# Optimization experiments

Measured on AMD Instinct MI355X. Metric: run time of the kernel, lower is better.

## Reference

```python
"""Hybrid streaming-encoder trunk: YOCO-style dual path with a short gated convolution mixer (self path) followed by multi-head latent attention layers that all read one shared compressed K/V (cross path).

Inputs:
  x          (BATCH, SEQ, D_MODEL) float32 residual stream
  positions  (BATCH, SEQ) int32 absolute frame positions (stream offset + index), used by rotary
  plus all learned parameters (see setup_inputs).
Output: (BATCH, SEQ, D_MODEL) float32.

All mixing is chunk-causal with CHUNK = 64: causal width-3 convolutions (left padded) and a block-causal chunk mask in attention.
"""
import jax, jax.numpy as jnp
from jax import lax

D_MODEL = 1024
BATCH = 8
SEQ = 2048
DEPTH = 2

CHUNK = 64
Q_BLOCK = 128
N_A = DEPTH // 2
N_B = DEPTH - N_A
CONV_W = 3
N_HEADS = 8
QK_NOPE = 128
QK_ROPE = 64
V_HEAD = 128
Q_LORA = 384
KV_LORA = 256
D_FF = 2816
ROPE_THETA = 10000.0
EPS = 1e-6
NEG_INF = -1e30
MAX_POS_OFFSET = 8192


def rms_norm(x, g):
    xf = x.astype(jnp.float32)
    y = xf * lax.rsqrt(jnp.mean(xf * xf, axis=-1, keepdims=True) + EPS)
    return (y * g.astype(jnp.float32)).astype(x.dtype)


def causal_dwconv(x, w):
    s = x.shape[1]
    xp = jnp.pad(x, ((0, 0), (CONV_W - 1, 0), (0, 0)))
    y = xp[:, 0:s, :] * w[0]
    for j in range(1, CONV_W):
        y = y + xp[:, j:j + s, :] * w[j]
    return y


def rope(x, positions):
    half = QK_ROPE // 2
    inv_freq = 1.0 / (ROPE_THETA ** (jnp.arange(half, dtype=jnp.float32) / half))
    ang = positions.astype(jnp.float32)[..., None] * inv_freq
    cos, sin = jnp.cos(ang), jnp.sin(ang)
    if x.ndim == 4:
        cos, sin = cos[:, :, None, :], sin[:, :, None, :]
    x1 = x[..., :half].astype(jnp.float32)
    x2 = x[..., half:].astype(jnp.float32)
    out = jnp.concatenate([x1 * cos - x2 * sin, x2 * cos + x1 * sin], axis=-1)
    return out.astype(x.dtype)


def short_conv_mixer(h, w_in, conv_w, w_out):
    b_gate, c_gate, u = jnp.split(h @ w_in, 3, axis=-1)
    return (b_gate * causal_dwconv(c_gate * u, conv_w)) @ w_out


def conv_ffn(h, w_up, conv_w, conv_b, w_down):
    g, v = jnp.split(h @ w_up, 2, axis=-1)
    g = causal_dwconv(g, conv_w) + conv_b
    return (jax.nn.silu(g) * v) @ w_down


def shared_kv(h, kv_in_norm, w_dkv, kv_latent_norm, w_kr, w_uk, w_uv, positions):
    b, s, _ = h.shape
    hn = rms_norm(h, kv_in_norm)
    c_kv = rms_norm(hn @ w_dkv, kv_latent_norm)
    k_rope = rope(hn @ w_kr, positions)
    k_nope = (c_kv @ w_uk).reshape(b, s, N_HEADS, QK_NOPE)
    v = (c_kv @ w_uv).reshape(b, s, N_HEADS, V_HEAD)
    return k_nope, k_rope, v


def mla_attention(h, w_dq, q_latent_norm, w_uq, w_o, k_nope, k_rope, v, positions):
    b, s, _ = h.shape
    c_q = rms_norm(h @ w_dq, q_latent_norm)
    q = (c_q @ w_uq).reshape(b, s, N_HEADS, QK_NOPE + QK_ROPE)
    q_nope = q[..., :QK_NOPE]
    q_rope = rope(q[..., QK_NOPE:], positions)
    scale = (QK_NOPE + QK_ROPE) ** -0.5
    nb = s // Q_BLOCK
    qn_blocks = q_nope.reshape(b, nb, Q_BLOCK, N_HEADS, QK_NOPE).transpose(1, 0, 2, 3, 4)
    qr_blocks = q_rope.reshape(b, nb, Q_BLOCK, N_HEADS, QK_ROPE).transpose(1, 0, 2, 3, 4)
    key_chunk = jnp.arange(s) // CHUNK

    def attend_block(args):
        qn, qr, blk = args
        sc = (jnp.einsum('bqhd,bkhd->bhqk', qn, k_nope)
              + jnp.einsum('bqhr,bkr->bhqk', qr, k_rope)).astype(jnp.float32) * scale
        q_chunk = (blk * Q_BLOCK + jnp.arange(Q_BLOCK)) // CHUNK
        mask = key_chunk[None, :] <= q_chunk[:, None]
        sc = jnp.where(mask[None, None], sc, NEG_INF)
        p = jax.nn.softmax(sc, axis=-1).astype(v.dtype)
        return jnp.einsum('bhqk,bkhd->bqhd', p, v)

    o = lax.map(attend_block, (qn_blocks, qr_blocks, jnp.arange(nb)))
    o = o.transpose(1, 0, 2, 3, 4).reshape(b, s, N_HEADS * V_HEAD)
    return o @ w_o


def setup_inputs(seed: int = 0) -> dict:
    key = jax.random.key(seed)
    ks = jax.random.split(key, 32)
    f32 = jnp.float32
    resid = (2 * DEPTH) ** -0.5

    def w(k, shape, fan_in, extra=1.0):
        return jax.random.normal(k, shape, f32) * (fan_in ** -0.5) * extra

    def gain(k, shape):
        return 1.0 + 0.02 * jax.random.normal(k, shape, f32)

    x = jax.random.normal(ks[0], (BATCH, SEQ, D_MODEL), f32)
    offsets = jax.random.randint(ks[1], (BATCH, 1), 0, MAX_POS_OFFSET, dtype=jnp.int32)
    positions = offsets + jnp.arange(SEQ, dtype=jnp.int32)[None, :]
    return {
        'x': x,
        'positions': positions,
        'attn_norm': gain(ks[2], (DEPTH, D_MODEL)),
        'ffn_norm': gain(ks[3], (DEPTH, D_MODEL)),
        'final_norm': gain(ks[4], (D_MODEL,)),
        'sc_w_in': w(ks[5], (N_A, D_MODEL, 3 * D_MODEL), D_MODEL),
        'sc_conv_w': w(ks[6], (N_A, CONV_W, D_MODEL), CONV_W),
        'sc_w_out': w(ks[7], (N_A, D_MODEL, D_MODEL), D_MODEL, resid),
        'kv_in_norm': gain(ks[8], (D_MODEL,)),
        'w_dkv': w(ks[9], (D_MODEL, KV_LORA), D_MODEL),
        'kv_latent_norm': gain(ks[10], (KV_LORA,)),
        'w_kr': w(ks[11], (D_MODEL, QK_ROPE), D_MODEL),
        'w_uk': w(ks[12], (KV_LORA, N_HEADS * QK_NOPE), KV_LORA),
        'w_uv': w(ks[13], (KV_LORA, N_HEADS * V_HEAD), KV_LORA),
        'w_dq': w(ks[14], (N_B, D_MODEL, Q_LORA), D_MODEL),
        'q_latent_norm': gain(ks[15], (N_B, Q_LORA)),
        'w_uq': w(ks[16], (N_B, Q_LORA, N_HEADS * (QK_NOPE + QK_ROPE)), Q_LORA),
        'w_o': w(ks[17], (N_B, N_HEADS * V_HEAD, D_MODEL), N_HEADS * V_HEAD, resid),
        'ffn_w_up': w(ks[18], (DEPTH, D_MODEL, 2 * D_FF), D_MODEL),
        'ffn_conv_w': w(ks[19], (DEPTH, CONV_W, D_FF), CONV_W),
        'ffn_conv_b': 0.02 * jax.random.normal(ks[20], (DEPTH, D_FF), f32),
        'ffn_w_down': w(ks[21], (DEPTH, D_FF, D_MODEL), D_FF, resid),
    }


def reference(x, positions, attn_norm, ffn_norm, final_norm, sc_w_in, sc_conv_w, sc_w_out,
              kv_in_norm, w_dkv, kv_latent_norm, w_kr, w_uk, w_uv,
              w_dq, q_latent_norm, w_uq, w_o,
              ffn_w_up, ffn_conv_w, ffn_conv_b, ffn_w_down):
    h = x
    kv = None
    for layer in range(DEPTH):
        hn = rms_norm(h, attn_norm[layer])
        if layer < N_A:
            h = h + short_conv_mixer(hn, sc_w_in[layer], sc_conv_w[layer], sc_w_out[layer])
        else:
            i = layer - N_A
            k_nope, k_rope, v = kv
            h = h + mla_attention(hn, w_dq[i], q_latent_norm[i], w_uq[i], w_o[i],
                                  k_nope, k_rope, v, positions)
        h = h + conv_ffn(rms_norm(h, ffn_norm[layer]), ffn_w_up[layer], ffn_conv_w[layer],
                         ffn_conv_b[layer], ffn_w_down[layer])
        if layer == N_A - 1:
            kv = shared_kv(h, kv_in_norm, w_dkv, kv_latent_norm, w_kr, w_uk, w_uv, positions)
    return rms_norm(h, final_norm)
```

## Files before the change

kernel.hip:

```cpp
#include <hip/hip_runtime.h>
#include <hip/hip_cooperative_groups.h>
#include <cstdio>
#include <cstdint>
namespace pg8 {
#define PG8_LAS __attribute__((address_space(3)))
typedef unsigned short bf16_t;
typedef short bf16x8 __attribute__((ext_vector_type(8)));
typedef float f32x4 __attribute__((ext_vector_type(4)));
typedef unsigned u32x4 __attribute__((ext_vector_type(4)));
constexpr int BM = 256, BK = 64, HALF = 128, HTB = HALF * BK * 2  , STAGE_BYTES = 8 * HTB, NXCD = 8, WGM = 8;

__host__ __device__ __forceinline__ int lds_byte(int r, int c) { const int st = (r >> 4) * 2 + (c >> 5), rr = r & 15, cc = c & 31, ob = rr * 64 + cc * 2; return st * 1024 + (ob ^ (((ob >> 9) & 1) << 5)); }
__host__ __device__ __forceinline__ void stage_rc(int b, int& R, int& C) { const int st = b / 1024, sb = b % 1024, swz = sb ^ (((sb >> 9) & 1) << 5); R = (st >> 1) * 16 + swz / 64; C = (st & 1) * 32 + (swz % 64) / 2; }
__host__ __device__ __forceinline__ int perm32(int rho) { const int n = rho >> 4, i = rho & 15; return 8 * (i >> 2) + 4 * n + (i & 3); }

struct Unit { int pm, pn; };
struct Gemm { const bf16_t* A; const bf16_t* Bt; int M, N, K; };

struct StaticOrder {
    int nM, nN, nwg, G, c;
    __host__ __device__ void init(int M, int N, int G_, int c_) { nM = M / BM; nN = N / BM; nwg = nM * nN; G = G_; c = c_; }
    __host__ __device__ bool next(int i, Unit& u) const {
        const long L = (long)i * G + c; if (L >= nwg) return false;
        int wgid = (int)L; { const int q = nwg / NXCD, r = nwg % NXCD, xcd = wgid % NXCD, off = wgid / NXCD; wgid = (xcd < r ? xcd * (q + 1) : r * (q + 1) + (xcd - r) * q) + off; }
// ... 15 lines not shown
    static constexpr bool PERM = true, AFTER_DRAIN = false;
    bf16_t* O0; bf16_t* O1; int split_cols; int ldc; const float* ssq;
    __device__ __forceinline__ void operator()(const f32x4 (&acc)[2][2][4][2], const Unit& u, int wr, int wc, int fr, int fq) const {
        const int row0 = u.pm * BM + wr * 64 + fr; int colt = u.pn * BM; bf16_t* base = O0;
        if (colt >= split_cols) { base = O1; colt -= split_cols; }
        const int col0 = colt + wc * 32 + 8 * fq;
#pragma unroll
        for (int ai = 0; ai < 2; ++ai)
#pragma unroll
            for (int m = 0; m < 4; ++m) { const int row = row0 + ai * HALF + m * 16; const float sc = ssq ? row_rstd(ssq, row) : 1.f;
                bf16_t* rowp = base + (size_t)row * ldc + col0;
#pragma unroll
                for (int bj = 0; bj < 2; ++bj) { const f32x4 v0 = acc[ai][bj][m][0] * sc, v1 = acc[ai][bj][m][1] * sc;
                    u32x4 w; w.x = cvt_pk_bf16(v0[0], v0[1]); w.y = cvt_pk_bf16(v0[2], v0[3]); w.z = cvt_pk_bf16(v1[0], v1[1]); w.w = cvt_pk_bf16(v1[2], v1[3]);
                    *(u32x4*)(rowp + bj * HALF) = w; } }
    }
};
struct EpiF32S {
    static constexpr bool PERM = false, AFTER_DRAIN = false;
    float* O; int ldc; const float* ssq;
    __device__ __forceinline__ void operator()(const f32x4 (&acc)[2][2][4][2], const Unit& u, int wr, int wc, int fr, int fq) const {
        const int row0 = u.pm * BM + wr * 64 + fr; const int col0 = u.pn * BM + wc * 32 + 4 * fq;
#pragma unroll
        for (int ai = 0; ai < 2; ++ai)
#pragma unroll
            for (int m = 0; m < 4; ++m) { const int row = row0 + ai * HALF + m * 16; const float sc = row_rstd(ssq, row);
                float* rowp = O + (size_t)row * ldc + col0;
#pragma unroll
                for (int bj = 0; bj < 2; ++bj)
#pragma unroll
                    for (int n = 0; n < 2; ++n) *(f32x4*)(rowp + bj * HALF + n * 16) = acc[ai][bj][m][n] * sc; }
    }
};
struct EpiRes {
    static constexpr bool PERM = false, AFTER_DRAIN = false;
    const float* base; float* out; bf16_t* hb; float* ssq; int ldc;
    __device__ __forceinline__ void operator()(const f32x4 (&acc)[2][2][4][2], const Unit& u, int wr, int wc, int fr, int fq) const {
        typedef unsigned u32x2v __attribute__((ext_vector_type(2)));
        const int row0 = u.pm * BM + wr * 64 + fr; const int col0 = u.pn * BM + wc * 32 + 4 * fq;
#pragma unroll
        for (int ai = 0; ai < 2; ++ai)
#pragma unroll
            for (int m = 0; m < 4; ++m) { const int row = row0 + ai * HALF + m * 16; const size_t off = (size_t)row * ldc + col0; float s = 0.f;
#pragma unroll
                for (int bj = 0; bj < 2; ++bj)
#pragma unroll
                    for (int n = 0; n < 2; ++n) { const f32x4 h = *(const f32x4*)(base + off + bj * HALF + n * 16) + acc[ai][bj][m][n];
                        *(f32x4*)(out + off + bj * HALF + n * 16) = h;
                        u32x2v w; w.x = cvt_pk_bf16(h[0], h[1]); w.y = cvt_pk_bf16(h[2], h[3]); *(u32x2v*)(hb + off + bj * HALF + n * 16) = w;
                        s += (h[0] * h[0] + h[1] * h[1]) + (h[2] * h[2] + h[3] * h[3]); }
                s += __shfl_xor(s, 16); s += __shfl_xor(s, 32);
                if (fq == 0) ssq[(size_t)row * 16 + u.pn * 4 + wc] = s;
                asm volatile("" ::: "memory"); }
    }
};
template <class Epi, class Sched, bool ALIGN_EPI = false, bool SP2 = false>
__device__ __forceinline__ void gemm_phase(PG8_LAS unsigned char* lds, const Gemm g, const Sched& S, const Epi& E) {
    int tid_ = threadIdx.x; asm volatile("" : "+v"(tid_));
    const int tid = tid_, wid = __builtin_amdgcn_readfirstlane(tid >> 6), lane = tid & 63, wr = wid >> 2, wc = wid & 3, fr = lane & 15, fq = lane >> 4;
    const int K = g.K, nt = K / BK;
    unsigned voffA[2], voffB[2];
#pragma unroll
    for (int i = 0; i < 2; ++i) { int R, C; stage_rc(tid * 16 + i * 8192, R, C); const int Rb = Epi::PERM ? ((R & ~31) + perm32(R & 31)) : R;
        voffA[i] = (unsigned)(R * K + C) * 2u; voffB[i] = (unsigned)(Rb * K + C) * 2u; }
    const size_t kstep = (size_t)(BK * 2);
    const size_t hstep = (size_t)HALF * K * 2;
    const size_t tstep = 2 * hstep;
    const unsigned ldsw = (unsigned)wid * 1024u;
    const int aoff = lds_byte(wr * 64 + fr, fq * 8), boff = lds_byte(wc * 32 + fr, fq * 8);
#define PG8_SA(b, h) (((b) * 2 + (h)) * HTB)
#define PG8_SB(b, h) ((4 + (b) * 2 + (h)) * HTB)
#define PG8_STAGE(bufoff, gbase, voff) do { _Pragma("unroll") for (int _i = 0; _i < 2; ++_i) \
        __builtin_amdgcn_global_load_lds((const unsigned*)((const char*)(gbase) + (voff)[_i]), (PG8_LAS unsigned*)(lds + (bufoff) + ldsw + _i * 8192), 16, 0, 0); } while (0)
#define PG8_LDA(dst, b, h) do { _Pragma("unroll") for (int m = 0; m < 4; ++m) _Pragma("unroll") for (int k = 0; k < 2; ++k) dst[m][k] = *(const PG8_LAS bf16x8*)(lds + PG8_SA(b, h) + aoff + m * 2048 + k * 1024); } while (0)
#define PG8_LDB(dst, b, h) do { _Pragma("unroll") for (int n = 0; n < 2; ++n) _Pragma("unroll") for (int k = 0; k < 2; ++k) dst[n][k] = *(const PG8_LAS bf16x8*)(lds + PG8_SB(b, h) + boff + n * 2048 + k * 1024); } while (0)
#define PG8_MMA(ai, bj, At, Bt) do { __builtin_amdgcn_s_setprio(1); _Pragma("unroll") for (int m = 0; m < 4; ++m) _Pragma("unroll") for (int n = 0; n < 2; ++n) _Pragma("unroll") for (int k = 0; k < 2; ++k) \
        acc[ai][bj][m][n] = __builtin_amdgcn_mfma_f32_16x16x32_bf16(Bt[n][k], At[m][k], acc[ai][bj][m][n], 0, 0, 0); __builtin_amdgcn_s_setprio(0); } while (0)
#define PG8_WAIT_V(n) asm volatile("s_waitcnt vmcnt(" #n ")" ::: "memory")
#define PG8_WAIT_L(n) asm volatile("s_waitcnt lgkmcnt(" #n ")" ::: "memory")
#define PG8_BAR __builtin_amdgcn_s_barrier()
#define PG8_SCHED __builtin_amdgcn_sched_barrier(0)
    Unit cur, nxt; int ui = 0;
    if (!S.next(0, cur)) return;
    f32x4 acc[2][2][4][2];
#pragma unroll
    for (int a = 0; a < 2; ++a)
#pragma unroll
        for (int b = 0; b < 2; ++b)
#pragma unroll
            for (int m = 0; m < 4; ++m)
#pragma unroll
                for (int n = 0; n < 2; ++n) acc[a][b][m][n] = (f32x4){0.f, 0.f, 0.f, 0.f};
    bf16x8 At[4][2], B0[2][2], B1[2][2];
    const char* cA = (const char*)g.A + (size_t)cur.pm * tstep; const char* cB = (const char*)g.Bt + (size_t)cur.pn * tstep;
    S.a_ready(cur);
    if constexpr (SP2) {
        PG8_STAGE(PG8_SB(0, 0), cB, voffB); PG8_STAGE(PG8_SB(0, 1), cB + hstep, voffB); PG8_STAGE(PG8_SA(0, 0), cA, voffA); PG8_STAGE(PG8_SA(0, 1), cA + hstep, voffA);
        if (wr == 1) PG8_BAR;
        PG8_WAIT_V(2); PG8_BAR;
        PG8_STAGE(PG8_SB(1, 0), cB + kstep, voffB); PG8_STAGE(PG8_SA(1, 0), cA + kstep, voffA); PG8_STAGE(PG8_SB(1, 1), cB + hstep + kstep, voffB);
        PG8_WAIT_V(6); PG8_BAR;
    } else {
        PG8_STAGE(PG8_SB(0, 0), cB, voffB); PG8_STAGE(PG8_SA(0, 0), cA, voffA); PG8_STAGE(PG8_SB(0, 1), cB + hstep, voffB); PG8_STAGE(PG8_SA(0, 1), cA + hstep, voffA);
        if (wr == 1) PG8_BAR;
        PG8_WAIT_V(4); PG8_BAR;
        PG8_STAGE(PG8_SB(1, 0), cB + kstep, voffB); PG8_STAGE(PG8_SA(1, 0), cA + kstep, voffA); PG8_STAGE(PG8_SB(1, 1), cB + hstep + kstep, voffB);
// ... 213 lines not shown
  if (hi == 0) li_l[r32] = l_reg; asm volatile("s_waitcnt lgkmcnt(0)" ::: "memory");
  float rli[16];
#pragma unroll
  for (int r = 0; r < 16; ++r) rli[r] = __builtin_amdgcn_rcpf(li_l[crow(r, hi)]);
  unsigned short* Ow = O + (rowbase + q0 + wid * 32) * 1024 + h * 128;
#pragma unroll
  for (int r = 0; r < 16; ++r) { const int orow = crow(r, hi);
#pragma unroll
    for (int d0 = 0; d0 < 4; ++d0) { const unsigned w = cvtpk(o[d0][r] * rli[r], 0.f); Ow[(long)orow * 1024 + d0 * 32 + r32] = (unsigned short)(w & 0xffffu); } }
  __syncthreads();
#undef SLOAD
#undef SWRITE
}
#undef SBAR
}

namespace cg = cooperative_groups;
#ifndef PROBE_ATT
#define PROBE_ATT 1
#endif
#ifndef PROBE_SYNC
#define PROBE_SYNC 0
#endif
#ifndef PROBE_PRO
#define PROBE_PRO 1
#endif
#ifndef PROBE_ELT
#define PROBE_ELT 1
#endif
#define LAS __attribute__((address_space(3)))
typedef unsigned short bf16;
typedef float f32x4 __attribute__((ext_vector_type(4)));
typedef float f32x2 __attribute__((ext_vector_type(2)));
typedef unsigned v4u __attribute__((ext_vector_type(4)));
typedef unsigned v2u __attribute__((ext_vector_type(2)));
constexpr int NWAVES = 8, NTHR = 512;
constexpr int M = 16384, D = 1024, SEQ = 2048, DFF = 2816, NUP = 2 * DFF, NSC = 3 * D, NCOMB = 768, NKV = 2048, NQ = 1536, KVL = 256, QL = 384;
constexpr size_t MiB = 1u << 20;
constexpr size_t WS_SSQ = 0;
constexpr size_t WS_CS = 1 * MiB;
constexpr size_t WS_WIN = 5 * MiB;
constexpr size_t WS_WOUT = 11 * MiB;
constexpr size_t WS_WUP = 13 * MiB;
constexpr size_t WS_WDN = 24 * MiB;
constexpr size_t WS_WCOMB = 30 * MiB;
constexpr size_t WS_WUKV = 32 * MiB;
constexpr size_t WS_WUQ = 33 * MiB;
constexpr size_t WS_WO = 35 * MiB;
constexpr size_t WS_HB = 37 * MiB;
constexpr size_t WS_BIG = 69 * MiB;
constexpr size_t WS_BAR = WS_BIG + 176 * MiB;
constexpr size_t WS_END = WS_BAR + 1 * MiB;
constexpr size_t HB_CKV = WS_HB, HB_CQ = WS_HB + 8 * MiB, HB_KR = WS_HB + 20 * MiB;
constexpr size_t BIG_G = WS_BIG, BIG_V = WS_BIG + 88 * MiB;
constexpr size_t BIG_SC = WS_BIG, BIG_MIX = WS_BIG + 96 * MiB;
constexpr size_t BIG_COMB = WS_BIG, BIG_O = WS_BIG, BIG_Q = WS_BIG + 48 * MiB, BIG_KN = WS_BIG + 96 * MiB, BIG_VV = WS_BIG + 128 * MiB;
constexpr int RING_BYTES = 131072, LDSX_OFF = RING_BYTES, LDS_BYTES = RING_BYTES + 8192;

#define RLX_AGENT __ATOMIC_RELAXED, __HIP_MEMORY_SCOPE_AGENT
#define XB_TMO      128
#define XB_XCNT(j)  (256  + 64 * (j))
#define XB_XSUB(j)  (1280 + 64 * (j))
#define XB_XGEN(j)  (2304 + 64 * (j))
#define XB_TOP      3328
#define XB_TOPGEN   3392
#define XCD_BAR_WORDS 3456
#define XB_SPIN_CAP (1u << 18)

__device__ __forceinline__ unsigned xb_ld(unsigned* p)              { return __hip_atomic_load(p, __ATOMIC_RELAXED, __HIP_MEMORY_SCOPE_AGENT); }
__device__ __forceinline__ unsigned xb_add(unsigned* p, unsigned v) { return __hip_atomic_fetch_add(p, v, __ATOMIC_RELAXED, __HIP_MEMORY_SCOPE_AGENT); }
__device__ __forceinline__ unsigned xb_xcc_id() { return (unsigned)__builtin_amdgcn_s_getreg((3 << 11) | 20) & 0xFu; }
#define XB_SPIN(cond, bar) do { unsigned _sp = 0; while (cond) { __builtin_amdgcn_s_sleep(1); \
    if ((++_sp & 255u) == 0u) { if (xb_ld(&(bar)[XB_TMO])) break; if (_sp > XB_SPIN_CAP) { atomicAdd(&(bar)[XB_TMO], 1u); break; } } } } while (0)

struct XcdBarrier {
    unsigned* bar; unsigned x;
    volatile LAS unsigned* st;
};

__device__ __forceinline__ XcdBarrier xcd_barrier_post(unsigned* bar, volatile LAS unsigned* st) {
    XcdBarrier b; b.bar = bar; b.x = xb_xcc_id(); b.st = st;
    if (threadIdx.x == 0) (void)xb_add(&bar[XB_XCNT(b.x)], 1u);
    return b;
}
__device__ __forceinline__ void xcd_barrier_complete(unsigned* bar, unsigned x, unsigned& nloc, unsigned& nx) {
    const unsigned G = gridDim.x * gridDim.y * gridDim.z;
    unsigned sum, cnt, mine, sp = 0u;
    for (;;) {
        sum = 0u; cnt = 0u; mine = 0u;
#pragma unroll
        for (unsigned j = 0; j < 16; ++j) { const unsigned c = xb_ld(&bar[XB_XCNT(j)]); sum += c; cnt += (c > 0u) ? 1u : 0u; mine = (j == x) ? c : mine; }
        if (sum == G) break;
        __builtin_amdgcn_s_sleep(1);
        if ((++sp & 255u) == 0u) { if (xb_ld(&bar[XB_TMO])) break; if (sp > XB_SPIN_CAP) { atomicAdd(&bar[XB_TMO], 1u); break; } }
    }
    nloc = mine > 0u ? mine : 1u; nx = cnt > 0u ? cnt : 1u;
}

__device__ __forceinline__ void xcd_barrier(const XcdBarrier& b) {
    asm volatile("s_waitcnt vmcnt(0)" ::: "memory");
    __syncthreads();
    if (threadIdx.x == 0) {
        unsigned* bar = b.bar;
        __builtin_amdgcn_s_waitcnt(0);
        unsigned nloc = b.st[0], nx = b.st[1];
        if (nloc == 0u) { xcd_barrier_complete(bar, b.x, nloc, nx); b.st[0] = nloc; b.st[1] = nx; }
        const unsigned old = xb_add(&bar[XB_XSUB(b.x)], 1u);
        const unsigned gen = old / nloc;
        if (old + 1u == (gen + 1u) * nloc) {
            __builtin_amdgcn_fence(__ATOMIC_RELEASE, "agent");
            asm volatile("s_waitcnt vmcnt(0)" ::: "memory");
            const unsigned og = xb_add(&bar[XB_TOP], 1u);
            const unsigned tg = og / nx;
            if (og + 1u == (tg + 1u) * nx) xb_add(&bar[XB_TOPGEN], 1u);
            else XB_SPIN(xb_ld(&bar[XB_TOPGEN]) == tg, bar);
            __builtin_amdgcn_fence(__ATOMIC_ACQUIRE, "agent");
            xb_add(&bar[XB_XGEN(b.x)], 1u);
            asm volatile("s_waitcnt vmcnt(0)" ::: "memory");
        } else {
            XB_SPIN(xb_ld(&bar[XB_XGEN(b.x)]) == gen, bar);
            __builtin_amdgcn_fence(__ATOMIC_ACQUIRE, "agent");
            asm volatile("s_waitcnt vmcnt(0)" ::: "memory");
        }
    }
    __syncthreads();
}

struct Args { const float* in[22]; const int* pos; float* out; unsigned char* ws; };

__device__ __forceinline__ unsigned f2bf(float f) { unsigned u = __builtin_bit_cast(unsigned, f); return (u + 0x7fffu + ((u >> 16) & 1u)) >> 16; }
__device__ __forceinline__ unsigned pk2(float lo, float hi) { return f2bf(lo) | (f2bf(hi) << 16); }
__device__ __forceinline__ float bflo(unsigned w) { return __uint_as_float(w << 16); }
__device__ __forceinline__ float bfhi(unsigned w) { return __uint_as_float(w & 0xffff0000u); }
__device__ __forceinline__ float wave_sum(float v) {
#pragma unroll
    for (int o = 1; o < 64; o <<= 1) v += __shfl_xor(v, o);
    return v;
}
__device__ __forceinline__ void transpose_item(const float* W, int K, int N, bf16* WT, int row_off, const float* gain, LAS float* scr, int item, int lane) {
    const int nblk = N / 32, kb = item / nblk, nb = item % nblk, k0 = 64 * kb, n0 = 32 * nb;
#pragma unroll 8
    for (int i = 0; i < 32; ++i) { const int kk = 2 * i + (lane >> 5); const float g = gain ? gain[k0 + kk] : 1.f; scr[kk * 33 + (lane & 31)] = W[(size_t)(k0 + kk) * N + n0 + (lane & 31)] * g; }
    asm volatile("s_waitcnt lgkmcnt(0)" ::: "memory");
    const int c = lane & 7;
#pragma unroll
    for (int j = 0; j < 4; ++j) { const int n = (lane >> 3) + 8 * j; const LAS float* s = scr + (8 * c) * 33 + n;
        v4u o; o.x = pk2(s[0 * 33], s[1 * 33]); o.y = pk2(s[2 * 33], s[3 * 33]); o.z = pk2(s[4 * 33], s[5 * 33]); o.w = pk2(s[6 * 33], s[7 * 33]);
        *(v4u*)(WT + (size_t)(row_off + n0 + n) * K + k0 + 8 * c) = o; }
    asm volatile("s_waitcnt lgkmcnt(0)" ::: "memory");
}
struct TJob { const float* W; int K, N; bf16* WT; int row_off; const float* gain; };
__device__ __forceinline__ int tjob_items(const TJob& j) { return (j.K / 64) * (j.N / 32); }

__device__ __forceinline__ void sincos_red(double r, float& sn, float& cs_) {
    const double y = 0.5 * r, y2 = y * y;
    double s = -7.6471637318198164759e-13;
    s = s * y2 + 1.6059043836821614599e-10;
    s = s * y2 - 2.5052108385441718775e-8;
    s = s * y2 + 2.7557319223985890653e-6;
    s = s * y2 - 1.9841269841269841270e-4;
    s = s * y2 + 8.3333333333333333333e-3;
    s = s * y2 - 1.6666666666666666667e-1;
    s = s * y2 + 1.0; s *= y;
    double c = 4.7794773323873852974e-14;
    c = c * y2 - 1.1470745597729724714e-11;
    c = c * y2 + 2.0876756987868098979e-9;
    c = c * y2 - 2.7557319223985890653e-7;
    c = c * y2 + 2.4801587301587301587e-5;
    c = c * y2 - 1.3888888888888888889e-3;
    c = c * y2 + 4.1666666666666666667e-2;
    c = c * y2 - 0.5;
    c = c * y2 + 1.0;
    sn = (float)(2.0 * s * c); cs_ = (float)(1.0 - 2.0 * s * s);
}

__global__ void __launch_bounds__(NTHR) fwd_megakernel(Args args) {
    extern __shared__ __attribute__((aligned(16))) unsigned char lds[];
    cg::grid_group grid = cg::this_grid();
    const int G = gridDim.x, bx = blockIdx.x;
#define PHASE_IDS int tid_ = threadIdx.x; asm volatile("" : "+v"(tid_)); const int tid = tid_, lane = tid & 63, wave = __builtin_amdgcn_readfirstlane(tid >> 6); \
    const int vcu = (G % 8 == 0) ? (bx % 8) * (G / 8) + bx / 8 : bx; const int gw = vcu * NWAVES + wave, NGW = G * NWAVES; const int gt = bx * NTHR + tid, NGT = G * NTHR; \
    (void)lane; (void)gw; (void)NGW; (void)gt; (void)NGT; (void)vcu;
    unsigned char* ws = args.ws;
    LAS unsigned char* ldsl = (LAS unsigned char*)lds;
    const float* x = args.in[0];
    const float *attn_norm = args.in[2], *ffn_norm = args.in[3], *final_norm = args.in[4], *sc_w_in = args.in[5], *sc_conv_w = args.in[6], *sc_w_out = args.in[7];
    const float *kv_in_norm = args.in[8], *w_dkv = args.in[9], *kv_latent_norm = args.in[10], *w_kr = args.in[11], *w_uk = args.in[12], *w_uv = args.in[13];
    const float *w_dq = args.in[14], *q_latent_norm = args.in[15], *w_uq = args.in[16], *w_o = args.in[17];
    const float *ffn_w_up = args.in[18], *ffn_conv_w = args.in[19], *ffn_conv_b = args.in[20], *ffn_w_down = args.in[21];
    float* out = args.out;
    float* ssq = (float*)(ws + WS_SSQ); float* cst = (float*)(ws + WS_CS);
    bf16 *Win = (bf16*)(ws + WS_WIN), *Wout = (bf16*)(ws + WS_WOUT), *Wup = (bf16*)(ws + WS_WUP), *Wdn = (bf16*)(ws + WS_WDN), *Wcomb = (bf16*)(ws + WS_WCOMB),
         *Wukv = (bf16*)(ws + WS_WUKV), *Wuq = (bf16*)(ws + WS_WUQ), *Wo = (bf16*)(ws + WS_WO), *hb = (bf16*)(ws + WS_HB);

    for (int u = threadIdx.x; u < (LDS_BYTES - LDSX_OFF) / 4; u += NTHR) ((LAS unsigned*)(ldsl + LDSX_OFF))[u] = 0u;
    if (bx == 0) for (int u = threadIdx.x; u < XCD_BAR_WORDS; u += NTHR) ((unsigned*)(ws + WS_BAR))[u] = 0u;
    __syncthreads();
    for (int rep_ = 0; rep_ < PROBE_PRO; ++rep_) {
        PHASE_IDS
        LAS float* scr = (LAS float*)(ldsl + wave * 16384);
        int base = 0;
#define TJ(W_, K_, N_, WT_, RO_, G_) { const int n_ = ((K_) / 64) * ((N_) / 32); int it = gw; if (it < base) it += ((base - it + NGW - 1) / NGW) * NGW; \
            for (; it < base + n_; it += NGW) transpose_item(W_, K_, N_, WT_, RO_, G_, scr, it - base, lane); base += n_; }
        TJ(sc_w_in, D, NSC, Win, 0, attn_norm) TJ(sc_w_out, D, D, Wout, 0, nullptr) TJ(ffn_w_up, D, NUP, Wup, 0, ffn_norm) TJ(ffn_w_down, DFF, D, Wdn, 0, nullptr)
        TJ(w_dkv, D, KVL, Wcomb, 0, kv_in_norm) TJ(w_kr, D, 64, Wcomb, 256, kv_in_norm) TJ(w_dq, D, QL, Wcomb, 320, attn_norm + D)
        TJ(w_uk, KVL, D, Wukv, 0, nullptr) TJ(w_uv, KVL, D, Wukv, 1024, nullptr) TJ(w_uq, QL, NQ, Wuq, 0, nullptr) TJ(w_o, D, D, Wo, 0, nullptr)
        for (int i = gt; i < 64 * D / 8; i += NGT) *(v4u*)(Wcomb + (size_t)704 * D + (size_t)i * 8) = (v4u){0u, 0u, 0u, 0u};
        for (int m = gw; m < M; m += NGW) {
            const f32x4* xr = (const f32x4*)(x + (size_t)m * D) + lane; unsigned long long* o8 = (unsigned long long*)(hb + (size_t)m * D) + lane; float s = 0.f;
#pragma unroll
            for (int j = 0; j < 4; ++j) { const f32x4 v = xr[64 * j]; s += (v[0] * v[0] + v[1] * v[1]) + (v[2] * v[2] + v[3] * v[3]);
                o8[64 * j] = (unsigned long long)pk2(v[0], v[1]) | ((unsigned long long)pk2(v[2], v[3]) << 32); }
            s = wave_sum(s);
            if (lane < 16) ssq[(size_t)m * 16 + lane] = lane == 0 ? s : 0.f;
        }
        for (int i = gt; i < M * 32; i += NGT) { const int row = i >> 5, f = i & 31;
            double inv = 1.0; for (int k = 0; k < f; ++k) inv *= 0.74989420933245582730;
            const double ang = (double)args.pos[row] * inv;
            const double kq = __builtin_rint(ang * 0.15915494309189535);
            double r = ang - kq * 6.283185307179586; r -= kq * 2.4492935982947064e-16;
            float sn, cs_; sincos_red(r, sn, cs_);
            cst[(size_t)row * 64 + f] = cs_; cst[(size_t)row * 64 + 32 + f] = sn; }
    }
    grid.sync();
    const XcdBarrier xbar = xcd_barrier_post((unsigned*)(ws + WS_BAR), (volatile LAS unsigned*)(ldsl + LDSX_OFF));
    for (int rep_ = 0; rep_ < PROBE_SYNC; ++rep_) xcd_barrier(xbar);

#pragma nounroll
    for (int layer = 0; layer < 2; ++layer) {
        if (layer == 0) {
            { pg8::Gemm g{hb, Win, M, NSC, D}; pg8::StaticOrder S; S.init(M, NSC, G, bx);
              pg8::EpiBf16S E{(bf16*)(ws + BIG_SC), nullptr, 1 << 30, NSC, ssq};
              pg8::gemm_phase<pg8::EpiBf16S, pg8::StaticOrder, true, true>(ldsl, g, S, E); }
            xcd_barrier(xbar);
            for (int rep_ = 0; rep_ < PROBE_ELT; ++rep_) { PHASE_IDS const bf16* sc = (const bf16*)(ws + BIG_SC); bf16* mix = (bf16*)(ws + BIG_MIX);
              for (int it = gt; it < (M / 16) * (D / 8); it += NGT) { const int tb = it / (D / 8), cgp = it % (D / 8), t0 = tb * 16, c0 = cgp * 8;
                float w0[8], w1[8], w2[8], p1[8], p2[8];
#pragma unroll
                for (int e = 0; e < 8; ++e) { w0[e] = sc_conv_w[c0 + e]; w1[e] = sc_conv_w[D + c0 + e]; w2[e] = sc_conv_w[2 * D + c0 + e]; p1[e] = 0.f; p2[e] = 0.f; }
                if (t0 % SEQ != 0) {
                    const v4u c2 = *(const v4u*)(sc + (size_t)(t0 - 2) * NSC + D + c0), u2 = *(const v4u*)(sc + (size_t)(t0 - 2) * NSC + 2 * D + c0);
                    const v4u c1 = *(const v4u*)(sc + (size_t)(t0 - 1) * NSC + D + c0), u1 = *(const v4u*)(sc + (size_t)(t0 - 1) * NSC + 2 * D + c0);
#pragma unroll
                    for (int w = 0; w < 4; ++w) { p2[2 * w] = bflo(c2[w]) * bflo(u2[w]); p2[2 * w + 1] = bfhi(c2[w]) * bfhi(u2[w]); p1[2 * w] = bflo(c1[w]) * bflo(u1[w]); p1[2 * w + 1] = bfhi(c1[w]) * bfhi(u1[w]); }
                }
#pragma unroll 4
                for (int t = 0; t < 16; ++t) { const size_t ro = (size_t)(t0 + t) * NSC + c0;
                    const v4u bb = *(const v4u*)(sc + ro), cc = *(const v4u*)(sc + ro + D), uu = *(const v4u*)(sc + ro + 2 * D); float cu[8], y[8];
#pragma unroll
                    for (int w = 0; w < 4; ++w) { cu[2 * w] = bflo(cc[w]) * bflo(uu[w]); cu[2 * w + 1] = bfhi(cc[w]) * bfhi(uu[w]); }
#pragma unroll
                    for (int e = 0; e < 8; ++e) { y[e] = w0[e] * p2[e] + w1[e] * p1[e] + w2[e] * cu[e]; p2[e] = p1[e]; p1[e] = cu[e]; }
                    v4u o;
#pragma unroll
                    for (int w = 0; w < 4; ++w) o[w] = pk2(bflo(bb[w]) * y[2 * w], bfhi(bb[w]) * y[2 * w + 1]);
                    *(v4u*)(mix + (size_t)(t0 + t) * D + c0) = o; } } }
            xcd_barrier(xbar);
            { pg8::Gemm g{(const bf16*)(ws + BIG_MIX), Wout, M, D, D}; pg8::StaticOrder S; S.init(M, D, G, bx);
              pg8::EpiRes E{x, out, hb, ssq, D};
              pg8::gemm_phase<pg8::EpiRes, pg8::StaticOrder, true, true>(ldsl, g, S, E); }
            xcd_barrier(xbar);
        } else {
            { pg8::Gemm g{hb, Wcomb, M, NCOMB, D}; pg8::StaticOrder S; S.init(M, NCOMB, G, bx);
              pg8::EpiF32S E{(float*)(ws + BIG_COMB), NCOMB, ssq};
              pg8::gemm_phase<pg8::EpiF32S, pg8::StaticOrder, true, true>(ldsl, g, S, E); }
            xcd_barrier(xbar);
            { PHASE_IDS const float* comb = (const float*)(ws + BIG_COMB); bf16* ckv = (bf16*)(ws + HB_CKV); bf16* cq = (bf16*)(ws + HB_CQ); bf16* kr = (bf16*)(ws + HB_KR);
              for (int m = gw; m < M; m += NGW) { const float* row = comb + (size_t)m * NCOMB;
                { const f32x4 v = *((const f32x4*)row + lane); const float s = wave_sum((v[0] * v[0] + v[1] * v[1]) + (v[2] * v[2] + v[3] * v[3]));
                  const float r = __builtin_amdgcn_rsqf(s * (1.f / KVL) + 1e-6f); const f32x4 gn = *((const f32x4*)kv_latent_norm + lane);
                  v2u o; o.x = pk2(v[0] * r * gn[0], v[1] * r * gn[1]); o.y = pk2(v[2] * r * gn[2], v[3] * r * gn[3]); *((v2u*)(ckv + (size_t)m * KVL) + lane) = o; }
                { const int i = lane & 31; const float x1 = row[256 + i], x2 = row[288 + i], c = cst[(size_t)m * 64 + i], s = cst[(size_t)m * 64 + 32 + i];
                  const float o = lane < 32 ? x1 * c - x2 * s : x2 * c + x1 * s; kr[(size_t)m * 64 + lane] = (bf16)f2bf(o); }
                { f32x2 v[3]; float s = 0.f;
#pragma unroll
                  for (int j = 0; j < 3; ++j) { v[j] = *((const f32x2*)(row + 320 + j * 128) + lane); s += v[j][0] * v[j][0] + v[j][1] * v[j][1]; }
                  s = wave_sum(s); const float r = __builtin_amdgcn_rsqf(s * (1.f / QL) + 1e-6f);
#pragma unroll
                  for (int j = 0; j < 3; ++j) { const f32x2 gn = *((const f32x2*)(q_latent_norm + j * 128) + lane);
                    *((unsigned*)(cq + (size_t)m * QL + j * 128) + lane) = pk2(v[j][0] * r * gn[0], v[j][1] * r * gn[1]); } } }
              LAS float* scr = (LAS float*)(ldsl + wave * 16384);
              const TJob j0{ffn_w_up + (size_t)D * NUP, D, NUP, Wup, 0, ffn_norm + D}, j1{ffn_w_down + (size_t)DFF * D, DFF, D, Wdn, 0, nullptr};
              const int n0 = tjob_items(j0), n1 = tjob_items(j1);
              for (int it = gw; it < n0 + n1; it += NGW) { if (it < n0) transpose_item(j0.W, j0.K, j0.N, j0.WT, 0, j0.gain, scr, it, lane); else transpose_item(j1.W, j1.K, j1.N, j1.WT, 0, nullptr, scr, it - n0, lane); } }
            xcd_barrier(xbar);
            { pg8::Gemm g{(const bf16*)(ws + HB_CKV), Wukv, M, NKV, KVL}; pg8::StaticOrder S; S.init(M, NKV, G, bx);
              pg8::EpiBf16S E{(bf16*)(ws + BIG_KN), (bf16*)(ws + BIG_VV), 1024, 1024, nullptr};
              pg8::gemm_phase<pg8::EpiBf16S, pg8::StaticOrder, true, true>(ldsl, g, S, E); }
            { pg8::Gemm g{(const bf16*)(ws + HB_CQ), Wuq, M, NQ, QL}; pg8::StaticOrder S; S.init(M, NQ, G, bx);
              pg8::EpiBf16S E{(bf16*)(ws + BIG_Q), nullptr, 1 << 30, NQ, nullptr};
              pg8::gemm_phase<pg8::EpiBf16S, pg8::StaticOrder, true, true>(ldsl, g, S, E); }
            xcd_barrier(xbar);
            for (int rep_ = 0; rep_ < PROBE_ATT; ++rep_) { PHASE_IDS for (int p = vcu; p < 256; p += G) { const int bh = p >> 2, s4 = p & 3;
                att::attn_unit((const bf16*)(ws + BIG_Q), (const bf16*)(ws + BIG_KN), (const bf16*)(ws + HB_KR), (const bf16*)(ws + BIG_VV), cst, (bf16*)(ws + BIG_O), bh >> 3, bh & 7, 7 - s4, (char*)lds);
                att::attn_unit((const bf16*)(ws + BIG_Q), (const bf16*)(ws + BIG_KN), (const bf16*)(ws + HB_KR), (const bf16*)(ws + BIG_VV), cst, (bf16*)(ws + BIG_O), bh >> 3, bh & 7, s4, (char*)lds); } }
            xcd_barrier(xbar);
            { pg8::Gemm g{(const bf16*)(ws + BIG_O), Wo, M, D, D}; pg8::StaticOrder S; S.init(M, D, G, bx);
              pg8::EpiRes E{out, out, hb, ssq, D};
              pg8::gemm_phase<pg8::EpiRes, pg8::StaticOrder, true, true>(ldsl, g, S, E); }
            xcd_barrier(xbar);
        }
        { pg8::Gemm g{hb, Wup, M, NUP, D}; pg8::StaticOrder S; S.init(M, NUP, G, bx);
          pg8::EpiBf16S E{(bf16*)(ws + BIG_G), (bf16*)(ws + BIG_V), DFF, DFF, ssq};
          pg8::gemm_phase<pg8::EpiBf16S, pg8::StaticOrder, true, true>(ldsl, g, S, E); }
        xcd_barrier(xbar);
        { PHASE_IDS const bf16* gg = (const bf16*)(ws + BIG_G); bf16* vv = (bf16*)(ws + BIG_V); const float* cw = ffn_conv_w + (size_t)layer * 3 * DFF; const float* cb = ffn_conv_b + (size_t)layer * DFF;
          for (int it = gt; it < (M / 16) * (DFF / 8); it += NGT) { const int tb = it / (DFF / 8), cgp = it % (DFF / 8), t0 = tb * 16, c0 = cgp * 8;
            float w0[8], w1[8], w2[8], bs[8], p1[8], p2[8];
#pragma unroll
            for (int e = 0; e < 8; ++e) { w0[e] = cw[c0 + e]; w1[e] = cw[DFF + c0 + e]; w2[e] = cw[2 * DFF + c0 + e]; bs[e] = cb[c0 + e]; p1[e] = 0.f; p2[e] = 0.f; }
            if (t0 % SEQ != 0) { const v4u g2 = *(const v4u*)(gg + (size_t)(t0 - 2) * DFF + c0), g1 = *(const v4u*)(gg + (size_t)(t0 - 1) * DFF + c0);
#pragma unroll
                for (int w = 0; w < 4; ++w) { p2[2 * w] = bflo(g2[w]); p2[2 * w + 1] = bfhi(g2[w]); p1[2 * w] = bflo(g1[w]); p1[2 * w + 1] = bfhi(g1[w]); } }
#pragma unroll 4
            for (int t = 0; t < 16; ++t) { const size_t ro = (size_t)(t0 + t) * DFF + c0; const v4u g0 = *(const v4u*)(gg + ro), v0 = *(const v4u*)(vv + ro); float cu[8], y[8];
#pragma unroll
                for (int w = 0; w < 4; ++w) { cu[2 * w] = bflo(g0[w]); cu[2 * w + 1] = bfhi(g0[w]); }
#pragma unroll
                for (int e = 0; e < 8; ++e) { const float z = w0[e] * p2[e] + w1[e] * p1[e] + w2[e] * cu[e] + bs[e]; p2[e] = p1[e]; p1[e] = cu[e];
                    y[e] = z * __builtin_amdgcn_rcpf(1.f + __expf(-z)); }
                v4u o;
#pragma unroll
                for (int w = 0; w < 4; ++w) o[w] = pk2(y[2 * w] * bflo(v0[w]), y[2 * w + 1] * bfhi(v0[w]));
                *(v4u*)(vv + ro) = o; } } }
        xcd_barrier(xbar);
        { pg8::Gemm g{(const bf16*)(ws + BIG_V), Wdn, M, D, DFF}; pg8::StaticOrder S; S.init(M, D, G, bx);
          pg8::EpiRes E{out, out, hb, ssq, D};
          pg8::gemm_phase<pg8::EpiRes, pg8::StaticOrder, true, true>(ldsl, g, S, E); }
        xcd_barrier(xbar);
    }
    { PHASE_IDS
    for (int m = gw; m < M; m += NGW) { f32x4* xr = (f32x4*)(out + (size_t)m * D) + lane; f32x4 v[4]; float s = 0.f;
#pragma unroll
        for (int j = 0; j < 4; ++j) { v[j] = xr[64 * j]; s += (v[j][0] * v[j][0] + v[j][1] * v[j][1]) + (v[j][2] * v[j][2] + v[j][3] * v[j][3]); }
        const float r = __builtin_amdgcn_rsqf(wave_sum(s) * (1.f / D) + 1e-6f);
#pragma unroll
        for (int j = 0; j < 4; ++j) { const f32x4 gn = *((const f32x4*)final_norm + lane + 64 * j); xr[64 * j] = v[j] * r * gn; } } }
}

extern "C" void kernel_launch(void* const* d_in, const int* in_sizes, int n_in, void* d_out, int out_size, void* d_ws, size_t ws_size, hipStream_t stream) {
    static int grid_blocks = 0;
    if (grid_blocks == 0) {
        if (n_in != 22 || out_size != M * D || ws_size < WS_END) { fprintf(stderr, "kernel_launch: unexpected shapes: n_in %d out %d ws %zu (need %zu)\n", n_in, out_size, ws_size, (size_t)WS_END); grid_blocks = -1; return; }
        int dev = 0, cus = 0, per_cu = 0;
        hipGetDevice(&dev);
        hipDeviceGetAttribute(&cus, hipDeviceAttributeMultiprocessorCount, dev);
        if (hipFuncSetAttribute((const void*)fwd_megakernel, hipFuncAttributeMaxDynamicSharedMemorySize, LDS_BYTES) != hipSuccess) { fprintf(stderr, "kernel_launch: hipFuncSetAttribute failed\n"); grid_blocks = -1; return; }
        if (hipOccupancyMaxActiveBlocksPerMultiprocessor(&per_cu, (const void*)fwd_megakernel, NTHR, LDS_BYTES) != hipSuccess || per_cu < 1) { fprintf(stderr, "kernel_launch: occupancy query failed (%d)\n", per_cu); (void)hipGetLastError(); grid_blocks = -1; return; }
        grid_blocks = cus * per_cu;
    }
    if (grid_blocks < 0) return;
    Args a{};
    for (int i = 0; i < 22; ++i) a.in[i] = (const float*)d_in[i];
    a.pos = (const int*)d_in[1]; a.out = (float*)d_out; a.ws = (unsigned char*)d_ws;
    void* kargs[] = {&a};
    hipError_t e = hipLaunchCooperativeKernel((const void*)fwd_megakernel, dim3(grid_blocks), dim3(NTHR), kargs, LDS_BYTES, stream);
    if (e != hipSuccess) fprintf(stderr, "cooperative launch failed: %s (grid %d)\n", hipGetErrorString(e), grid_blocks);
}
```

Baseline: 1.383 ms.

## Fuse FFN causal conv and SiLU gating into the up-projection GEMM epilogue

Reorders the transposed up-projection weights so each output tile holds matching gate and value channels. The GEMM epilogue then applies the row RMS scale, the width-3 causal conv (using DPP lane rotates and LDS-exchanged halos between waves), SiLU and the gate multiply, and writes the bf16 activation directly. Rows at tile boundaries whose inputs come from the previous tile are saved as fp32 halo and head values and fixed up in a small pass after the barrier. This removes the round trip of the gate and value tensors through global memory and the separate full conv pass, in exchange for a more complex epilogue, a cross-tile fixup, and a few more LDS barriers.

```diff
diff --git a/kernel.hip b/kernel.hip
--- a/kernel.hip
+++ b/kernel.hip
@@ -91,6 +91,57 @@
                 s += __shfl_xor(s, 16); s += __shfl_xor(s, 32);
                 if (fq == 0) ssq[(size_t)row * 16 + u.pn * 4 + wc] = s;
                 asm volatile("" ::: "memory"); }
+    }
+};
+__device__ __forceinline__ float dpp_ror1(float v) { return __int_as_float(__builtin_amdgcn_update_dpp(0, __float_as_int(v), 0x121, 0xF, 0xF, false)); }
+__device__ __forceinline__ float dpp_ror2(float v) { return __int_as_float(__builtin_amdgcn_update_dpp(0, __float_as_int(v), 0x122, 0xF, 0xF, false)); }
+struct EpiGate {
+    static constexpr bool PERM = true, AFTER_DRAIN = false;
+    bf16_t* act; const float* ssq; const float* cw; const float* cb; float* halo; float* headg; float* headv; PG8_LAS float* X;
+    __device__ __forceinline__ void operator()(const f32x4 (&acc)[2][2][4][2], const Unit& u, int wr, int wc, int fr, int fq) const {
+        constexpr int FF = 2816;
+        const int row0 = u.pm * BM + wr * 64 + fr, ch0 = u.pn * 128 + wc * 32 + 8 * fq;
+#pragma unroll
+        for (int ai = 0; ai < 2; ++ai) { const int row = row0 + ai * HALF + 48; const float sc = row_rstd(ssq, row);
+            if (fr >= 14) { PG8_LAS float* xp = X + ((ai * 2 + wr) * 4 + wc) * 64 + (fr - 14) * 32 + 8 * fq;
+                *(PG8_LAS f32x4*)xp = acc[ai][0][3][0] * sc; *(PG8_LAS f32x4*)(xp + 4) = acc[ai][0][3][1] * sc;
+                if (ai == 1 && wr == 1) { float* hp = halo + ((size_t)u.pm * 2 + (fr - 14)) * FF + ch0; *(f32x4*)hp = acc[1][0][3][0] * sc; *(f32x4*)(hp + 4) = acc[1][0][3][1] * sc; } } }
+        float w0[8], w1[8], w2[8], bs[8];
+        { const f32x4 a0 = *(const f32x4*)(cw + ch0), a1 = *(const f32x4*)(cw + ch0 + 4), b0 = *(const f32x4*)(cw + FF + ch0), b1 = *(const f32x4*)(cw + FF + ch0 + 4);
+          const f32x4 c0 = *(const f32x4*)(cw + 2 * FF + ch0), c1 = *(const f32x4*)(cw + 2 * FF + ch0 + 4), d0 = *(const f32x4*)(cb + ch0), d1 = *(const f32x4*)(cb + ch0 + 4);
+#pragma unroll
+          for (int e = 0; e < 4; ++e) { w0[e] = a0[e]; w0[4 + e] = a1[e]; w1[e] = b0[e]; w1[4 + e] = b1[e]; w2[e] = c0[e]; w2[4 + e] = c1[e]; bs[e] = d0[e]; bs[4 + e] = d1[e]; } }
+        asm volatile("s_waitcnt lgkmcnt(0)" ::: "memory"); __builtin_amdgcn_s_barrier(); asm volatile("" ::: "memory");
+        const bool seq_start = (u.pm & 7) == 0;
+#pragma unroll
+        for (int ai = 0; ai < 2; ++ai) {
+            float prev[8];
+            if (ai == 0 && wr == 0) {
+#pragma unroll
+                for (int e = 0; e < 8; ++e) prev[e] = 0.f;
+            } else { const int pa = wr == 1 ? ai : 0, pw = wr == 1 ? 0 : 1; const PG8_LAS float* xp = X + ((pa * 2 + pw) * 4 + wc) * 64 + (fr == 14 ? 0 : 32) + 8 * fq;
+                const f32x4 q0 = *(const PG8_LAS f32x4*)xp, q1 = *(const PG8_LAS f32x4*)(xp + 4);
+#pragma unroll
+                for (int e = 0; e < 4; ++e) { prev[e] = q0[e]; prev[4 + e] = q1[e]; } }
+#pragma unroll
+            for (int m = 0; m < 4; ++m) { const int row = row0 + ai * HALF + m * 16; const float sc = row_rstd(ssq, row);
+                float cur[8], vv[8], y[8];
+#pragma unroll
+                for (int e = 0; e < 4; ++e) { cur[e] = acc[ai][0][m][0][e] * sc; cur[4 + e] = acc[ai][0][m][1][e] * sc; vv[e] = acc[ai][1][m][0][e] * sc; vv[4 + e] = acc[ai][1][m][1][e] * sc; }
+#pragma unroll
+                for (int e = 0; e < 8; ++e) { const float c1 = dpp_ror1(cur[e]), c2 = dpp_ror2(cur[e]), p1 = dpp_ror1(prev[e]), p2 = dpp_ror2(prev[e]);
+                    const float g1 = fr >= 1 ? c1 : p1, g2 = fr >= 2 ? c2 : p2;
+                    const float z = w0[e] * g2 + w1[e] * g1 + w2[e] * cur[e] + bs[e];
+                    y[e] = z * __builtin_amdgcn_rcpf(1.f + __builtin_amdgcn_exp2f(-1.4426950408889634f * z)) * vv[e]; }
+                const bool top = (ai == 0 && wr == 0 && m == 0 && !seq_start && fr < 2);
+                if (top) { float* hg = headg + ((size_t)u.pm * 2 + fr) * FF + ch0; float* hv = headv + ((size_t)u.pm * 2 + fr) * FF + ch0;
+                    *(f32x4*)hg = (f32x4){cur[0], cur[1], cur[2], cur[3]}; *(f32x4*)(hg + 4) = (f32x4){cur[4], cur[5], cur[6], cur[7]};
+                    *(f32x4*)hv = (f32x4){vv[0], vv[1], vv[2], vv[3]}; *(f32x4*)(hv + 4) = (f32x4){vv[4], vv[5], vv[6], vv[7]}; }
+                else { u32x4 w; w.x = cvt_pk_bf16(y[0], y[1]); w.y = cvt_pk_bf16(y[2], y[3]); w.z = cvt_pk_bf16(y[4], y[5]); w.w = cvt_pk_bf16(y[6], y[7]);
+                    *(u32x4*)(act + (size_t)row * FF + ch0) = w; }
+#pragma unroll
+                for (int e = 0; e < 8; ++e) prev[e] = cur[e]; }
+        }
     }
 };
 template <class Epi, class Sched, bool ALIGN_EPI = false, bool SP2 = false>
@@ -410,7 +461,7 @@
 constexpr size_t WS_BAR = WS_BIG + 176 * MiB;
 constexpr size_t WS_END = WS_BAR + 1 * MiB;
 constexpr size_t HB_CKV = WS_HB, HB_CQ = WS_HB + 8 * MiB, HB_KR = WS_HB + 20 * MiB;
-constexpr size_t BIG_G = WS_BIG, BIG_V = WS_BIG + 88 * MiB;
+constexpr size_t BIG_G = WS_BIG, BIG_V = WS_BIG + 88 * MiB, BIG_HALO = WS_BIG, BIG_HEADG = WS_BIG + 2 * MiB, BIG_HEADV = WS_BIG + 4 * MiB;
 constexpr size_t BIG_SC = WS_BIG, BIG_MIX = WS_BIG + 96 * MiB;
 constexpr size_t BIG_COMB = WS_BIG, BIG_O = WS_BIG, BIG_Q = WS_BIG + 48 * MiB, BIG_KN = WS_BIG + 96 * MiB, BIG_VV = WS_BIG + 128 * MiB;
 constexpr int RING_BYTES = 131072, LDSX_OFF = RING_BYTES, LDS_BYTES = RING_BYTES + 8192;
@@ -495,16 +546,20 @@
     for (int o = 1; o < 64; o <<= 1) v += __shfl_xor(v, o);
     return v;
 }
-__device__ __forceinline__ void transpose_item(const float* W, int K, int N, bf16* WT, int row_off, const float* gain, LAS float* scr, int item, int lane) {
+__device__ __forceinline__ void transpose_item(const float* W, int K, int N, bf16* WT, int row_off, const float* gain, LAS float* scr, int item, int lane, bool upmap = false) {
     const int nblk = N / 32, kb = item / nblk, nb = item % nblk, k0 = 64 * kb, n0 = 32 * nb;
-#pragma unroll 8
-    for (int i = 0; i < 32; ++i) { const int kk = 2 * i + (lane >> 5); const float g = gain ? gain[k0 + kk] : 1.f; scr[kk * 33 + (lane & 31)] = W[(size_t)(k0 + kk) * N + n0 + (lane & 31)] * g; }
+    float v[32];
+#pragma unroll
+    for (int i = 0; i < 32; ++i) { const int kk = 2 * i + (lane >> 5); v[i] = W[(size_t)(k0 + kk) * N + n0 + (lane & 31)]; }
+#pragma unroll
+    for (int i = 0; i < 32; ++i) { const int kk = 2 * i + (lane >> 5); const float g = gain ? gain[k0 + kk] : 1.f; scr[kk * 33 + (lane & 31)] = v[i] * g; }
     asm volatile("s_waitcnt lgkmcnt(0)" ::: "memory");
     const int c = lane & 7;
+    const int r0 = upmap ? 256 * ((n0 % 2816) / 128) + 128 * (n0 / 2816) + (n0 % 128) : n0;
 #pragma unroll
     for (int j = 0; j < 4; ++j) { const int n = (lane >> 3) + 8 * j; const LAS float* s = scr + (8 * c) * 33 + n;
         v4u o; o.x = pk2(s[0 * 33], s[1 * 33]); o.y = pk2(s[2 * 33], s[3 * 33]); o.z = pk2(s[4 * 33], s[5 * 33]); o.w = pk2(s[6 * 33], s[7 * 33]);
-        *(v4u*)(WT + (size_t)(row_off + n0 + n) * K + k0 + 8 * c) = o; }
+        *(v4u*)(WT + (size_t)(row_off + r0 + n) * K + k0 + 8 * c) = o; }
     asm volatile("s_waitcnt lgkmcnt(0)" ::: "memory");
 }
 struct TJob { const float* W; int K, N; bf16* WT; int row_off; const float* gain; };
@@ -558,11 +613,11 @@
         PHASE_IDS
         LAS float* scr = (LAS float*)(ldsl + wave * 16384);
         int base = 0;
-#define TJ(W_, K_, N_, WT_, RO_, G_) { const int n_ = ((K_) / 64) * ((N_) / 32); int it = gw; if (it < base) it += ((base - it + NGW - 1) / NGW) * NGW; \
-            for (; it < base + n_; it += NGW) transpose_item(W_, K_, N_, WT_, RO_, G_, scr, it - base, lane); base += n_; }
-        TJ(sc_w_in, D, NSC, Win, 0, attn_norm) TJ(sc_w_out, D, D, Wout, 0, nullptr) TJ(ffn_w_up, D, NUP, Wup, 0, ffn_norm) TJ(ffn_w_down, DFF, D, Wdn, 0, nullptr)
-        TJ(w_dkv, D, KVL, Wcomb, 0, kv_in_norm) TJ(w_kr, D, 64, Wcomb, 256, kv_in_norm) TJ(w_dq, D, QL, Wcomb, 320, attn_norm + D)
-        TJ(w_uk, KVL, D, Wukv, 0, nullptr) TJ(w_uv, KVL, D, Wukv, 1024, nullptr) TJ(w_uq, QL, NQ, Wuq, 0, nullptr) TJ(w_o, D, D, Wo, 0, nullptr)
+#define TJ(W_, K_, N_, WT_, RO_, G_, UM_) { const int n_ = ((K_) / 64) * ((N_) / 32); int it = gw; if (it < base) it += ((base - it + NGW - 1) / NGW) * NGW; \
+            for (; it < base + n_; it += NGW) transpose_item(W_, K_, N_, WT_, RO_, G_, scr, it - base, lane, UM_); base += n_; }
+        TJ(sc_w_in, D, NSC, Win, 0, attn_norm, false) TJ(sc_w_out, D, D, Wout, 0, nullptr, false) TJ(ffn_w_up, D, NUP, Wup, 0, ffn_norm, true) TJ(ffn_w_down, DFF, D, Wdn, 0, nullptr, false)
+        TJ(w_dkv, D, KVL, Wcomb, 0, kv_in_norm, false) TJ(w_kr, D, 64, Wcomb, 256, kv_in_norm, false) TJ(w_dq, D, QL, Wcomb, 320, attn_norm + D, false)
+        TJ(w_uk, KVL, D, Wukv, 0, nullptr, false) TJ(w_uv, KVL, D, Wukv, 1024, nullptr, false) TJ(w_uq, QL, NQ, Wuq, 0, nullptr, false) TJ(w_o, D, D, Wo, 0, nullptr, false)
         for (int i = gt; i < 64 * D / 8; i += NGT) *(v4u*)(Wcomb + (size_t)704 * D + (size_t)i * 8) = (v4u){0u, 0u, 0u, 0u};
         for (int m = gw; m < M; m += NGW) {
             const f32x4* xr = (const f32x4*)(x + (size_t)m * D) + lane; unsigned long long* o8 = (unsigned long long*)(hb + (size_t)m * D) + lane; float s = 0.f;
@@ -640,7 +695,7 @@
               LAS float* scr = (LAS float*)(ldsl + wave * 16384);
               const TJob j0{ffn_w_up + (size_t)D * NUP, D, NUP, Wup, 0, ffn_norm + D}, j1{ffn_w_down + (size_t)DFF * D, DFF, D, Wdn, 0, nullptr};
               const int n0 = tjob_items(j0), n1 = tjob_items(j1);
-              for (int it = gw; it < n0 + n1; it += NGW) { if (it < n0) transpose_item(j0.W, j0.K, j0.N, j0.WT, 0, j0.gain, scr, it, lane); else transpose_item(j1.W, j1.K, j1.N, j1.WT, 0, nullptr, scr, it - n0, lane); } }
+              for (int it = gw; it < n0 + n1; it += NGW) { if (it < n0) transpose_item(j0.W, j0.K, j0.N, j0.WT, 0, j0.gain, scr, it, lane, true); else transpose_item(j1.W, j1.K, j1.N, j1.WT, 0, nullptr, scr, it - n0, lane); } }
             xcd_barrier(xbar);
             { pg8::Gemm g{(const bf16*)(ws + HB_CKV), Wukv, M, NKV, KVL}; pg8::StaticOrder S; S.init(M, NKV, G, bx);
               pg8::EpiBf16S E{(bf16*)(ws + BIG_KN), (bf16*)(ws + BIG_VV), 1024, 1024, nullptr};
@@ -659,28 +714,17 @@
             xcd_barrier(xbar);
         }
         { pg8::Gemm g{hb, Wup, M, NUP, D}; pg8::StaticOrder S; S.init(M, NUP, G, bx);
-          pg8::EpiBf16S E{(bf16*)(ws + BIG_G), (bf16*)(ws + BIG_V), DFF, DFF, ssq};
-          pg8::gemm_phase<pg8::EpiBf16S, pg8::StaticOrder, true, true>(ldsl, g, S, E); }
+          pg8::EpiGate E{(bf16*)(ws + BIG_V), ssq, ffn_conv_w + (size_t)layer * 3 * DFF, ffn_conv_b + (size_t)layer * DFF, (float*)(ws + BIG_HALO), (float*)(ws + BIG_HEADG), (float*)(ws + BIG_HEADV), (LAS float*)(ldsl + LDSX_OFF + 256)};
+          pg8::gemm_phase<pg8::EpiGate, pg8::StaticOrder, true, true>(ldsl, g, S, E); }
         xcd_barrier(xbar);
-        { PHASE_IDS const bf16* gg = (const bf16*)(ws + BIG_G); bf16* vv = (bf16*)(ws + BIG_V); const float* cw = ffn_conv_w + (size_t)layer * 3 * DFF; const float* cb = ffn_conv_b + (size_t)layer * DFF;
-          for (int it = gt; it < (M / 16) * (DFF / 8); it += NGT) { const int tb = it / (DFF / 8), cgp = it % (DFF / 8), t0 = tb * 16, c0 = cgp * 8;
-            float w0[8], w1[8], w2[8], bs[8], p1[8], p2[8];
-#pragma unroll
-            for (int e = 0; e < 8; ++e) { w0[e] = cw[c0 + e]; w1[e] = cw[DFF + c0 + e]; w2[e] = cw[2 * DFF + c0 + e]; bs[e] = cb[c0 + e]; p1[e] = 0.f; p2[e] = 0.f; }
-            if (t0 % SEQ != 0) { const v4u g2 = *(const v4u*)(gg + (size_t)(t0 - 2) * DFF + c0), g1 = *(const v4u*)(gg + (size_t)(t0 - 1) * DFF + c0);
-#pragma unroll
-                for (int w = 0; w < 4; ++w) { p2[2 * w] = bflo(g2[w]); p2[2 * w + 1] = bfhi(g2[w]); p1[2 * w] = bflo(g1[w]); p1[2 * w + 1] = bfhi(g1[w]); } }
-#pragma unroll 4
-            for (int t = 0; t < 16; ++t) { const size_t ro = (size_t)(t0 + t) * DFF + c0; const v4u g0 = *(const v4u*)(gg + ro), v0 = *(const v4u*)(vv + ro); float cu[8], y[8];
-#pragma unroll
-                for (int w = 0; w < 4; ++w) { cu[2 * w] = bflo(g0[w]); cu[2 * w + 1] = bfhi(g0[w]); }
-#pragma unroll
-                for (int e = 0; e < 8; ++e) { const float z = w0[e] * p2[e] + w1[e] * p1[e] + w2[e] * cu[e] + bs[e]; p2[e] = p1[e]; p1[e] = cu[e];
-                    y[e] = z * __builtin_amdgcn_rcpf(1.f + __expf(-z)); }
-                v4u o;
-#pragma unroll
-                for (int w = 0; w < 4; ++w) o[w] = pk2(y[2 * w] * bflo(v0[w]), y[2 * w + 1] * bfhi(v0[w]));
-                *(v4u*)(vv + ro) = o; } } }
+        { PHASE_IDS const float* cw = ffn_conv_w + (size_t)layer * 3 * DFF; const float* cb = ffn_conv_b + (size_t)layer * DFF;
+          const float* halo = (const float*)(ws + BIG_HALO); const float* hg = (const float*)(ws + BIG_HEADG); const float* hv = (const float*)(ws + BIG_HEADV); bf16* act = (bf16*)(ws + BIG_V);
+          for (int it = gt; it < 64 * DFF; it += NGT) { const int pm = it / DFF, ch = it % DFF; if ((pm & 7) == 0) continue;
+            const float gm2 = halo[(size_t)(pm - 1) * 2 * DFF + ch], gm1 = halo[(size_t)((pm - 1) * 2 + 1) * DFF + ch], g0 = hg[(size_t)pm * 2 * DFF + ch], g1 = hg[(size_t)(pm * 2 + 1) * DFF + ch];
+            const float v0 = hv[(size_t)pm * 2 * DFF + ch], v1 = hv[(size_t)(pm * 2 + 1) * DFF + ch], w0 = cw[ch], w1 = cw[DFF + ch], w2 = cw[2 * DFF + ch], b = cb[ch];
+            const float z0 = w0 * gm2 + w1 * gm1 + w2 * g0 + b, z1 = w0 * gm1 + w1 * g0 + w2 * g1 + b;
+            act[(size_t)(pm * 256) * DFF + ch] = (bf16)f2bf(z0 * __builtin_amdgcn_rcpf(1.f + __expf(-z0)) * v0);
+            act[(size_t)(pm * 256 + 1) * DFF + ch] = (bf16)f2bf(z1 * __builtin_amdgcn_rcpf(1.f + __expf(-z1)) * v1); } }
         xcd_barrier(xbar);
         { pg8::Gemm g{(const bf16*)(ws + BIG_V), Wdn, M, D, DFF}; pg8::StaticOrder S; S.init(M, D, G, bx);
           pg8::EpiRes E{out, out, hb, ssq, D};
```

Result: faster. 1.246 ms (-9.9%).
